# Optimization experiments

Measured on AMD Instinct MI355X. Metric: run time of the kernel, lower is better.

The kernel has to match this reference:

```python
"""Hybrid decoder trunk: 4 pre-RMSNorm residual layers, each with one parallel-head-group token-mixing
sub-layer (forgetting attention | causal Conformer convolution module | HGRN2 gated linear recurrence)
and a dense SwiGLU FFN, followed by a final RMSNorm.

Inputs:  x (BATCH, SEQ, D_MODEL) float32 plus per-layer parameters stacked on a leading DEPTH axis.
Output:  (BATCH, SEQ, D_MODEL).
"""
import jax, jax.numpy as jnp
from jax import lax

D_MODEL = 1024
BATCH = 4
SEQ = 8192
DEPTH = 4

HEAD_DIM = 64
ATT_HEADS = 6
D_ATT = ATT_HEADS * HEAD_DIM
D_CONV = 256
CONV_WIDTH = 31
HGRN_HEADS = 6
D_HGRN = HGRN_HEADS * HEAD_DIM
D_MIX = D_ATT + D_CONV + D_HGRN
D_FF = -(-8 * D_MODEL // (3 * 256)) * 256
Q_BLOCK = 128
CHUNK = 64
IN_SIZES = (D_ATT, D_ATT, D_ATT, ATT_HEADS, 2 * D_CONV, D_HGRN, D_HGRN, D_HGRN, D_HGRN)
D_IN = D_ATT * 3 + ATT_HEADS + 2 * D_CONV + D_HGRN * 4
RMS_EPS = 1e-6
LN_EPS = 1e-5


def _split_points():
    pts, acc = [], 0
    for s in IN_SIZES[:-1]:
        acc += s
        pts.append(acc)
    return pts


def _rmsnorm(x, g):
    xf = x.astype(jnp.float32)
    y = xf * lax.rsqrt(jnp.mean(xf * xf, axis=-1, keepdims=True) + RMS_EPS)
    return (y * g.astype(jnp.float32)).astype(x.dtype)


def _layernorm(x, g, b):
    xf = x.astype(jnp.float32)
    mu = jnp.mean(xf, axis=-1, keepdims=True)
    xc = xf - mu
    var = jnp.mean(xc * xc, axis=-1, keepdims=True)
    y = xc * lax.rsqrt(var + LN_EPS)
    return (y * g.astype(jnp.float32) + b.astype(jnp.float32)).astype(x.dtype)


def _heads(t, n):
    B, T, _ = t.shape
    return t.reshape(B, T, n, -1).transpose(0, 2, 1, 3)


def _merge(t):
    B, H, T, Dh = t.shape
    return t.transpose(0, 2, 1, 3).reshape(B, T, H * Dh)


def forgetting_attention(q, k, v, log_f):
    """FoX: softmax(q.k/sqrt(d) + c_t - c_s) with c = cumsum(log f), causal, 128-query blocks.
    q, k, v: (B, H, T, Dh); log_f: (B, H, T) float32."""
    B, H, T, Dh = q.shape
    nb = T // Q_BLOCK
    c = jnp.cumsum(log_f.astype(jnp.float32), axis=-1)
    qb = q.reshape(B, H, nb, Q_BLOCK, Dh).transpose(2, 0, 1, 3, 4)
    cb = c.reshape(B, H, nb, Q_BLOCK).transpose(2, 0, 1, 3)
    kpos = jnp.arange(T)
    scale = HEAD_DIM ** -0.5

    def one_block(args):
        i, q_i, c_i = args
        s = jnp.einsum('bhqd,bhkd->bhqk', q_i, k).astype(jnp.float32) * scale
        s = s + (c_i[..., :, None] - c[..., None, :])
        qpos = i * Q_BLOCK + jnp.arange(Q_BLOCK)
        causal = kpos[None, :] <= qpos[:, None]
        s = jnp.where(causal, s, -jnp.inf)
        p = jax.nn.softmax(s, axis=-1).astype(v.dtype)
        return jnp.einsum('bhqk,bhkd->bhqd', p, v)

    o = lax.map(one_block, (jnp.arange(nb), qb, cb))
    return o.transpose(1, 2, 0, 3, 4).reshape(B, H, T, Dh)


def conformer_conv(u, conv_w, conv_b, ln_g, ln_b):
    """Causal Conformer convolution module body: GLU -> depthwise conv (width 31, left-padded)
    -> LayerNorm over channels -> swish. u: (B, T, 2*D_CONV) pointwise-projected input.
    The closing pointwise projection is this group's block of the shared output projection."""
    a, gate = jnp.split(u, 2, axis=-1)
    h = a * jax.nn.sigmoid(gate)
    h = lax.conv_general_dilated(
        h, conv_w[:, None, :], window_strides=(1,), padding=[(CONV_WIDTH - 1, 0)],
        dimension_numbers=('NWC', 'WIO', 'NWC'), feature_group_count=D_CONV) + conv_b
    h = _layernorm(h, ln_g, ln_b)
    return jax.nn.silu(h)


def hgrn2_recurrence(q, k, v, log_f):
    """S_t = diag(f_t) S_{t-1} + k_t^T v_t,  o_t = q_t S_t, chunkwise (intra-chunk pairwise decays,
    inter-chunk state carried by lax.scan). q, k, log_f: (B, H, T, Dk); v: (B, H, T, Dv); float32."""
    B, H, T, Dk = q.shape
    Dv = v.shape[-1]
    nc = T // CHUNK

    def to_chunks(t):
        return t.reshape(B, H, nc, CHUNK, t.shape[-1]).transpose(2, 0, 1, 3, 4)

    tri = jnp.tril(jnp.ones((CHUNK, CHUNK), dtype=bool))

    def step(S, inp):
        q_c, k_c, v_c, g_c = inp
        b = jnp.cumsum(g_c, axis=-2)
        diff = b[..., :, None, :] - b[..., None, :, :]
        decay = jnp.exp(jnp.where(tri[:, :, None], diff, -jnp.inf))
        a = jnp.einsum('bhtd,bhtsd,bhsd->bhts', q_c, decay, k_c)
        o = (jnp.einsum('bhts,bhsv->bhtv', a, v_c)
             + jnp.einsum('bhtd,bhdv->bhtv', q_c * jnp.exp(b), S))
        b_end = b[..., -1:, :]
        S = (jnp.exp(b_end[..., 0, :])[..., None] * S
             + jnp.einsum('bhsd,bhsv->bhdv', k_c * jnp.exp(b_end - b), v_c))
        return S, o

    S0 = jnp.zeros((B, H, Dk, Dv), jnp.float32)
    _, o = lax.scan(step, S0, (to_chunks(q), to_chunks(k), to_chunks(v), to_chunks(log_f)))
    return o.transpose(1, 2, 0, 3, 4).reshape(B, H, T, Dv)


def setup_inputs(seed: int = 0) -> dict:
    key = jax.random.key(seed)
    ks = jax.random.split(key, 16)
    f32 = jnp.float32

    def nrm(k, shape, scale):
        return jax.random.normal(k, shape, f32) * scale

    res_scale = (2 * DEPTH) ** -0.5
    return {
        "x": nrm(ks[0], (BATCH, SEQ, D_MODEL), 1.0),
        "norm_mix_g": 1.0 + nrm(ks[1], (DEPTH, D_MODEL), 0.02),
        "w_in": nrm(ks[2], (DEPTH, D_MODEL, D_IN), D_MODEL ** -0.5),
        "fgate_b": 2.0 + nrm(ks[3], (DEPTH, ATT_HEADS), 0.1),
        "conv_w": nrm(ks[4], (DEPTH, CONV_WIDTH, D_CONV), CONV_WIDTH ** -0.5),
        "conv_b": nrm(ks[5], (DEPTH, D_CONV), 0.02),
        "conv_ln_g": 1.0 + nrm(ks[6], (DEPTH, D_CONV), 0.02),
        "conv_ln_b": nrm(ks[7], (DEPTH, D_CONV), 0.02),
        "hgrn_lb_logits": nrm(ks[8], (DEPTH, D_HGRN), 0.5),
        "hgrn_norm_g": 1.0 + nrm(ks[9], (DEPTH, HEAD_DIM), 0.02),
        "w_out": nrm(ks[10], (DEPTH, D_MIX, D_MODEL), D_MIX ** -0.5 * res_scale),
        "norm_ffn_g": 1.0 + nrm(ks[11], (DEPTH, D_MODEL), 0.02),
        "w_ffn_in": nrm(ks[12], (DEPTH, D_MODEL, 2 * D_FF), D_MODEL ** -0.5),
        "w_ffn_out": nrm(ks[13], (DEPTH, D_FF, D_MODEL), D_FF ** -0.5 * res_scale),
        "norm_final_g": 1.0 + nrm(ks[14], (D_MODEL,), 0.02),
    }


def reference(x, norm_mix_g, w_in, fgate_b, conv_w, conv_b, conv_ln_g, conv_ln_b,
              hgrn_lb_logits, hgrn_norm_g, w_out, norm_ffn_g, w_ffn_in, w_ffn_out, norm_final_g):
    f32 = jnp.float32
    lb_all = jnp.cumsum(jax.nn.softmax(hgrn_lb_logits.astype(f32), axis=0), axis=0)
    lb_all = lb_all - lb_all[0:1]
    split_pts = _split_points()

    for l in range(DEPTH):
        h = _rmsnorm(x, norm_mix_g[l])
        z = h @ w_in[l]
        q_a, k_a, v_a, f_a, c_in, q_h, f_h, i_h, g_h = jnp.split(z, split_pts, axis=-1)

        log_fa = jax.nn.log_sigmoid(f_a.astype(f32) + fgate_b[l].astype(f32)).transpose(0, 2, 1)
        att = _merge(forgetting_attention(_heads(q_a, ATT_HEADS), _heads(k_a, ATT_HEADS),
                                          _heads(v_a, ATT_HEADS), log_fa))

        cnv = conformer_conv(c_in, conv_w[l], conv_b[l], conv_ln_g[l], conv_ln_b[l])

        lb = lb_all[l]
        f = lb + (1.0 - lb) * jax.nn.sigmoid(f_h.astype(f32))
        o_h = hgrn2_recurrence(_heads(q_h.astype(f32), HGRN_HEADS), _heads(1.0 - f, HGRN_HEADS),
                               _heads(i_h.astype(f32), HGRN_HEADS), _heads(jnp.log(f), HGRN_HEADS))
        o_h = _rmsnorm(o_h, hgrn_norm_g[l])
        hg = _merge(o_h).astype(x.dtype) * jax.nn.silu(g_h)

        mix = jnp.concatenate([att.astype(x.dtype), cnv.astype(x.dtype), hg], axis=-1) @ w_out[l]
        x = x + mix

        h = _rmsnorm(x, norm_ffn_g[l])
        gate, up = jnp.split(h @ w_ffn_in[l], 2, axis=-1)
        x = x + (jax.nn.silu(gate) * up) @ w_ffn_out[l]

    return _rmsnorm(x, norm_final_g)
```

## Files before the change

### kernel.hip

```cpp
#include <hip/hip_runtime.h>
#include <hip/hip_cooperative_groups.h>
#include <cstdio>
#include <cstdint>
namespace cg = cooperative_groups;
__device__ __forceinline__ int opaque_tid() { int t = threadIdx.x; asm volatile("" : "+v"(t)); return t; }
namespace pg8 {
#define PG8_LAS __attribute__((address_space(3)))
typedef unsigned short bf16_t;
typedef short bf16x8 __attribute__((ext_vector_type(8)));
typedef float f32x4 __attribute__((ext_vector_type(4)));
typedef unsigned u32x4 __attribute__((ext_vector_type(4)));
constexpr int BM = 256, BK = 64, HALF = 128, HTB = HALF * BK * 2  , STAGE_BYTES = 8 * HTB, NXCD = 8, WGM = 8;

__host__ __device__ __forceinline__ int lds_byte(int r, int c) { const int st = (r >> 4) * 2 + (c >> 5), rr = r & 15, cc = c & 31, ob = rr * 64 + cc * 2; return st * 1024 + (ob ^ (((ob >> 9) & 1) << 5)); }
__host__ __device__ __forceinline__ void stage_rc(int b, int& R, int& C) { const int st = b / 1024, sb = b % 1024, swz = sb ^ (((sb >> 9) & 1) << 5); R = (st >> 1) * 16 + swz / 64; C = (st & 1) * 32 + (swz % 64) / 2; }
__host__ __device__ __forceinline__ int perm32(int rho) { const int n = rho >> 4, i = rho & 15; return 8 * (i >> 2) + 4 * n + (i & 3); }

struct Unit { int pm, pn; };
struct Gemm { const bf16_t* A; const bf16_t* Bt; int M, N, K; };

struct StaticOrder {
    int nM, nN, nwg, G, c;
    __host__ __device__ void init(int M, int N, int G_, int c_) { nM = M / BM; nN = N / BM; nwg = nM * nN; G = G_; c = c_; }
    __host__ __device__ bool next(int i, Unit& u) const {
// ... 177 lines not shown
__device__ __forceinline__ float row_rstd(const float* ssq, int row, int fq) {
    const f32x4 p = *(const f32x4*)(ssq + (size_t)row * 16 + 4 * fq);
    float s = (p[0] + p[1]) + (p[2] + p[3]); s += __shfl_xor(s, 16); s += __shfl_xor(s, 32);
    return rsqrtf(s * (1.0f / D) + 1e-6f);
}
struct EpiIn {
    static constexpr bool PERM = true, AFTER_DRAIN = false;
    bf16_t* Z; float* ZF; const float* ssq;
    __device__ __forceinline__ void operator()(const pg8::f32x4 (&acc)[2][2][4][2], const pg8::Unit& u, int wr, int wc, int fr, int fq) const {
        const int row0 = u.pm * 256 + wr * 64 + fr, col0 = u.pn * 256 + wc * 32 + 8 * fq;
#pragma unroll
        for (int ai = 0; ai < 2; ++ai)
#pragma unroll
            for (int m = 0; m < 4; ++m) {
                const int row = row0 + ai * 128 + m * 16; const float rs = row_rstd(ssq, row, fq);
#pragma unroll
                for (int bj = 0; bj < 2; ++bj) {
                    const f32x4 v0 = acc[ai][bj][m][0] * rs, v1 = acc[ai][bj][m][1] * rs; const int c = col0 + bj * 128;
                    if (u.pn < 11) { u32x4 w; w.x = cvtpk(v0[0], v0[1]); w.y = cvtpk(v0[2], v0[3]); w.z = cvtpk(v1[0], v1[1]); w.w = cvtpk(v1[2], v1[3]); *(u32x4*)(Z + (size_t)row * ZP + c) = w; }
                    else { float* p = ZF + (size_t)row * ZFP + (c - 2816); *(f32x4*)p = v0; *(f32x4*)(p + 4) = v1; }
                }
            }
    }
};
struct EpiRes {
    static constexpr bool PERM = true, AFTER_DRAIN = false;
    const float* base; float* out; bf16_t* xb; float* ssq;
    __device__ __forceinline__ void operator()(const pg8::f32x4 (&acc)[2][2][4][2], const pg8::Unit& u, int wr, int wc, int fr, int fq) const {
        const int row0 = u.pm * 256 + wr * 64 + fr, col0 = u.pn * 256 + wc * 32 + 8 * fq;
#pragma unroll
        for (int ai = 0; ai < 2; ++ai)
#pragma unroll
            for (int m = 0; m < 4; ++m) {
                const int row = row0 + ai * 128 + m * 16; float q = 0.f;
#pragma unroll
                for (int bj = 0; bj < 2; ++bj) {
                    const size_t off = (size_t)row * D + col0 + bj * 128;
                    const f32x4 v0 = acc[ai][bj][m][0] + *(const f32x4*)(base + off), v1 = acc[ai][bj][m][1] + *(const f32x4*)(base + off + 4);
                    *(f32x4*)(out + off) = v0; *(f32x4*)(out + off + 4) = v1;
                    u32x4 w; w.x = cvtpk(v0[0], v0[1]); w.y = cvtpk(v0[2], v0[3]); w.z = cvtpk(v1[0], v1[1]); w.w = cvtpk(v1[2], v1[3]); *(u32x4*)(xb + off) = w;
                    q += (v0[0] * v0[0] + v0[1] * v0[1]) + (v0[2] * v0[2] + v0[3] * v0[3]) + (v1[0] * v1[0] + v1[1] * v1[1]) + (v1[2] * v1[2] + v1[3] * v1[3]);
                }
                q += __shfl_xor(q, 16); q += __shfl_xor(q, 32);
                if (fq == 0) ssq[(size_t)row * 16 + u.pn * 4 + wc] = q;
            }
    }
};
struct EpiGlu {
    static constexpr bool PERM = true, AFTER_DRAIN = false;
    bf16_t* H; const float* ssq;
    __device__ __forceinline__ void operator()(const pg8::f32x4 (&acc)[2][2][4][2], const pg8::Unit& u, int wr, int wc, int fr, int fq) const {
        const int row0 = u.pm * 256 + wr * 64 + fr, col0 = u.pn * 128 + wc * 32 + 8 * fq;
#pragma unroll
        for (int ai = 0; ai < 2; ++ai)
#pragma unroll
            for (int m = 0; m < 4; ++m) {
                const int row = row0 + ai * 128 + m * 16; const float rs = row_rstd(ssq, row, fq);
                float hv[8];
#pragma unroll
                for (int n = 0; n < 2; ++n)
#pragma unroll
                    for (int e = 0; e < 4; ++e) { const float g = acc[ai][0][m][n][e] * rs, up = acc[ai][1][m][n][e] * rs; hv[n * 4 + e] = siluf_(g) * up; }
                u32x4 w; w.x = cvtpk(hv[0], hv[1]); w.y = cvtpk(hv[2], hv[3]); w.z = cvtpk(hv[4], hv[5]); w.w = cvtpk(hv[6], hv[7]);
                *(u32x4*)(H + (size_t)row * DFF + col0) = w;
            }
    }
};
__device__ __forceinline__ int map_win(int n) {
    if (n < 1152) return n;
    if (n < 1158) return 3200 + (n - 1152);
    if (n < 1670) return Z_CV + (n - 1158);
    if (n < 2054) return Z_QH + (n - 1670);
    if (n < 2438) return 2816 + (n - 2054);
    if (n < 2822) return Z_IH + (n - 2438);
    return Z_GH + (n - 2822);
}
template <int MODE>
__device__ __forceinline__ void transpose_item(const float* W, int K, int N, bf16_t* WT, const float* gs, LAS float* scr, int item, int lane) {
    const int nblk = (N + 31) / 32, kb = item / nblk, nb = item % nblk, k0 = 64 * kb, n0 = 32 * nb;
    const int nn = n0 + (lane & 31);
#pragma unroll 8
    for (int i = 0; i < 32; ++i) { const int kk = 2 * i + (lane >> 5); float v = (nn < N) ? W[(size_t)(k0 + kk) * N + nn] : 0.f; if (gs) v *= gs[k0 + kk]; scr[kk * 33 + (lane & 31)] = v; }
    asm volatile("s_waitcnt lgkmcnt(0)" ::: "memory");
    const int c = lane & 7;
#pragma unroll
    for (int j = 0; j < 4; ++j) {
        const int nl = (lane >> 3) + 8 * j, n = n0 + nl; const LAS float* s = scr + (8 * c) * 33 + nl;
        if (n < N) {
            int row; float sc = 1.f;
            if (MODE == 0) { row = map_win(n); if (n < 384) sc = QSCALE; }
            else if (MODE == 2) { row = (n < DFF) ? ((n >> 7) * 256 + (n & 127)) : ((((n - DFF) >> 7) * 256) + 128 + ((n - DFF) & 127)); }
            else row = n;
            u32x4 o; o.x = cvtpk(s[0 * 33] * sc, s[1 * 33] * sc); o.y = cvtpk(s[2 * 33] * sc, s[3 * 33] * sc); o.z = cvtpk(s[4 * 33] * sc, s[5 * 33] * sc); o.w = cvtpk(s[6 * 33] * sc, s[7 * 33] * sc);
            *(u32x4*)(WT + (size_t)row * K + k0 + 8 * c) = o;
        }
    }
    asm volatile("s_waitcnt lgkmcnt(0)" ::: "memory");
}
__device__ __forceinline__ void prologue(const Args& a, LAS unsigned char* lds, int G, int bx) {
    const int tid = opaque_tid(), lane = tid & 63, wid = __builtin_amdgcn_readfirstlane(tid >> 6), gw = bx * 8 + wid, NGW = G * 8;
    LAS float* scr = (LAS float*)(lds + wid * 16384);
    constexpr int I_IN = 16 * 101, I_OUT = 16 * 32, I_FI = 16 * 176, I_FO = 44 * 32, I_L = I_IN + I_OUT + I_FI + I_FO;
    for (int it = gw; it < DEPTH * I_L; it += NGW) {
        const int l = it / I_L; int r = it % I_L;
        if (r < I_IN) { transpose_item<0>(a.w_in + (size_t)l * D * DIN, D, DIN, (bf16_t*)(a.ws + WS_WIN) + (size_t)l * NIN * D, a.norm_mix_g + l * D, scr, r, lane); continue; } r -= I_IN;
        if (r < I_OUT) { transpose_item<1>(a.w_out + (size_t)l * D * D, D, D, (bf16_t*)(a.ws + WS_WOUT) + (size_t)l * D * D, nullptr, scr, r, lane); continue; } r -= I_OUT;
        if (r < I_FI) { transpose_item<2>(a.w_ffn_in + (size_t)l * D * NFF, D, NFF, (bf16_t*)(a.ws + WS_WFI) + (size_t)l * NFF * D, a.norm_ffn_g + l * D, scr, r, lane); continue; } r -= I_FI;
        transpose_item<1>(a.w_ffn_out + (size_t)l * DFF * D, DFF, D, (bf16_t*)(a.ws + WS_WFO) + (size_t)l * D * DFF, nullptr, scr, r, lane);
    }
    bf16_t* xb = (bf16_t*)(a.ws + WS_XB); float* ssq = (float*)(a.ws + WS_SSQ);
    for (int m = gw; m < M; m += NGW) {
        const f32x4* xr = (const f32x4*)(a.x + (size_t)m * D) + lane; float s = 0.f;
        u32x2* o8 = (u32x2*)(xb + (size_t)m * D) + lane;
#pragma unroll
        for (int j = 0; j < 4; ++j) { const f32x4 v = xr[64 * j]; s += (v[0] * v[0] + v[1] * v[1]) + (v[2] * v[2] + v[3] * v[3]); u32x2 w; w.x = cvtpk(v[0], v[1]); w.y = cvtpk(v[2], v[3]); o8[64 * j] = w; }
        s = wave_sum(s);
        if (lane < 16) ssq[(size_t)m * 16 + lane] = (lane == 0) ? s : 0.f;
    }
}
__device__ __forceinline__ void final_norm(const Args& a, int G, int bx) {
    const int tid = opaque_tid(), lane = tid & 63, wid = __builtin_amdgcn_readfirstlane(tid >> 6), gw = bx * 8 + wid, NGW = G * 8;
    for (int m = gw; m < M; m += NGW) {
        f32x4* xr = (f32x4*)(a.out + (size_t)m * D) + lane; const f32x4* gr = (const f32x4*)a.norm_final_g + lane;
        f32x4 v[4]; float s = 0.f;
#pragma unroll
        for (int j = 0; j < 4; ++j) { v[j] = xr[64 * j]; s += (v[j][0] * v[j][0] + v[j][1] * v[j][1]) + (v[j][2] * v[j][2] + v[j][3] * v[j][3]); }
        const float rs = rsqrtf(wave_sum(s) * (1.f / D) + 1e-6f);
#pragma unroll
        for (int j = 0; j < 4; ++j) xr[64 * j] = v[j] * rs * gr[64 * j];
    }
}

__device__ __forceinline__ void attn_prep(LAS unsigned char* L, const bf16_t* Z, const float* ZF, const float* fgb, float* cs, float* kpm, int bh) {
    const int tid = opaque_tid(), lane = tid & 63, wid = tid >> 6, b = bh / 6, h = bh % 6;
    LAS float* wtot = (LAS float*)L;
    LAS float* tm = (LAS float*)(L + 64);
    LAS float* tl = (LAS float*)(L + 64 + 2048);
    const float fb = fgb[h];
    float lf[16]; float s = 0.f;
    const size_t r0 = (size_t)b * T + 16 * tid;
#pragma unroll
    for (int i = 0; i < 16; ++i) { const float x = ZF[(r0 + i) * ZFP + ZF_FA + h] + fb; lf[i] = fminf(x, 0.f) - log1pf(__expf(-fabsf(x))); s += lf[i]; }
    float inc = s;
#pragma unroll
    for (int o = 1; o < 64; o <<= 1) { const float t = __shfl_up(inc, o); if (lane >= o) inc += t; }
    if (lane == 63) wtot[wid] = inc;
    float mx = 0.f;
#pragma unroll 4
    for (int i = 0; i < 16; ++i) {
        const u32x4* kp = (const u32x4*)(Z + (r0 + i) * ZP + Z_KA + h * 64); float n2 = 0.f;
#pragma unroll
        for (int c = 0; c < 8; ++c) { const u32x4 w = kp[c];
#pragma unroll
            for (int e = 0; e < 4; ++e) { const float lo = bflo(w[e]), hi = bfhi(w[e]); n2 += lo * lo + hi * hi; } }
        mx = fmaxf(mx, n2);
    }
    tm[tid] = mx;
    __syncthreads();
    float run = inc - s;
    for (int w = 0; w < wid; ++w) run += wtot[w];
#pragma unroll
    for (int i = 0; i < 16; ++i) { run += lf[i]; cs[(size_t)bh * T + 16 * tid + i] = run; }
    if (tid < 128) tl[tid] = fmaxf(fmaxf(tm[4 * tid], tm[4 * tid + 1]), fmaxf(tm[4 * tid + 2], tm[4 * tid + 3]));
    __syncthreads();
    if (tid < 128) { float p = 0.f; for (int i = 0; i <= tid; ++i) p = fmaxf(p, tl[i]); kpm[bh * 128 + tid] = p; }
    __syncthreads();
}

constexpr int AK_STR = 144, AV_STR = 192, AK_BYTES = 64 * AK_STR, AV_BYTES = 64 * AV_STR, A_VOFF = 2 * AK_BYTES, A_BOFF = A_VOFF + 2 * AV_BYTES, A_VOTE = A_BOFF + 512;
__device__ __forceinline__ void attn_unit(LAS unsigned char* L, const bf16_t* Z, const float* cs, const float* kpm, bf16_t* MIX, int bh, int qb) {
    const int tid = opaque_tid(), lane = tid & 63, r32 = lane & 31, hi = lane >> 5; const int wid = __builtin_amdgcn_readfirstlane(tid >> 6);
    const int b = bh / 6, h = bh % 6; const size_t rowbase = (size_t)b * T; const int q0 = qb * 256, t0 = q0 + wid * 32;
    bf16x8 qr[4];
    { const bf16_t* Qp = Z + (rowbase + t0 + r32) * ZP + Z_QA + h * 64 + hi * 8;
#pragma unroll
      for (int d0 = 0; d0 < 4; ++d0) qr[d0] = *(const bf16x8*)(Qp + d0 * 16); }
    float qn2 = 0.f;
#pragma unroll
    for (int d0 = 0; d0 < 4; ++d0)
#pragma unroll
        for (int e = 0; e < 8; ++e) { const float v = bf2f((unsigned short)qr[d0][e]); qn2 += v * v; }
    qn2 += __shfl_xor(qn2, 32);
    const float qn = sqrtf(qn2) * 1.001f;
    const float* csb = cs + (size_t)bh * T; const float cref = csb[q0];
    const int srow = tid >> 3, sch = tid & 7;
    const bf16_t* Kg = Z + rowbase * ZP + Z_KA + h * 64 + sch * 8; const bf16_t* Vg = Z + rowbase * ZP + Z_VA + h * 64 + sch * 8;
    int j = (q0 + 256) / 64 - 1;
    u32x4 kreg = *(const u32x4*)(Kg + (size_t)(64 * j + srow) * ZP), vreg = *(const u32x4*)(Vg + (size_t)(64 * j + srow) * ZP);
    float cval = (tid < 64) ? csb[64 * j + tid] : 0.f;
    *(LAS u32x4*)(L + srow * AK_STR + sch * 16) = kreg; *(LAS u32x4*)(L + A_VOFF + srow * AV_STR + sch * 16) = vreg;
    if (tid < 64) ((LAS float*)(L + A_BOFF))[tid] = (cref - cval) * LOG2E;
    __syncthreads();
    float m = -1e30f, l = 0.f; f32x16 o[2]; o[0] = f32x16{}; o[1] = f32x16{};
    int buf = 0;
    const int tq = (lane & 15) >> 2, tp = lane & 3, tg1 = (lane >> 4) & 1;
    for (;;) {
        const bool more = j > 0;
        if (more) { kreg = *(const u32x4*)(Kg + (size_t)(64 * (j - 1) + srow) * ZP); vreg = *(const u32x4*)(Vg + (size_t)(64 * (j - 1) + srow) * ZP); cval = (tid < 64) ? csb[64 * (j - 1) + tid] : 0.f; }
        const int k0 = 64 * j;
        if (k0 <= t0 + 31) {
            const LAS unsigned char* Kb = L + buf * AK_BYTES; const LAS unsigned char* Vb = L + A_VOFF + buf * AV_BYTES;
            const LAS float* kbp = (const LAS float*)(L + A_BOFF + buf * 256) + 4 * hi;
            f32x16 p0, p1;
#pragma unroll
            for (int i = 0; i < 4; ++i) { const f32x4 ta = *(const LAS f32x4*)(kbp + 8 * i), tb = *(const LAS f32x4*)(kbp + 32 + 8 * i);
#pragma unroll
                for (int e = 0; e < 4; ++e) { p0[4 * i + e] = ta[e]; p1[4 * i + e] = tb[e]; } }
#pragma unroll
            for (int d0 = 0; d0 < 4; ++d0) {
                const bf16x8 a0 = *(const LAS bf16x8*)(Kb + r32 * AK_STR + d0 * 32 + hi * 16), a1 = *(const LAS bf16x8*)(Kb + (32 + r32) * AK_STR + d0 * 32 + hi * 16);
                p0 = __builtin_amdgcn_mfma_f32_32x32x16_bf16(a0, qr[d0], p0, 0, 0, 0); p1 = __builtin_amdgcn_mfma_f32_32x32x16_bf16(a1, qr[d0], p1, 0, 0, 0);
            }
            if (k0 + 63 > t0) { const int tt = t0 + r32;
#pragma unroll
                for (int r = 0; r < 16; ++r) { const int kv = k0 + crow(r, hi); if (kv > tt) p0[r] = -INFINITY; if (kv + 32 > tt) p1[r] = -INFINITY; } }
            float mx = fmaxf(p0[0], p1[0]);
#pragma unroll
            for (int r = 1; r < 16; ++r) mx = fmaxf(mx, fmaxf(p0[r], p1[r]));
            mx = fmaxf(mx, __shfl_xor(mx, 32));
            const float mnew = fmaxf(m, mx), alpha = __builtin_amdgcn_exp2f(m - mnew);
            float sum = 0.f;
#pragma unroll
            for (int r = 0; r < 16; ++r) { p0[r] = __builtin_amdgcn_exp2f(p0[r] - mnew); p1[r] = __builtin_amdgcn_exp2f(p1[r] - mnew); sum += p0[r] + p1[r]; }
            l = l * alpha + sum; m = mnew;
#pragma unroll
            for (int r = 0; r < 16; ++r) { o[0][r] *= alpha; o[1][r] *= alpha; }
            u32x4 pw[4];
#pragma unroll
            for (int e = 0; e < 4; ++e) { pw[0][e] = cvtpk(p0[2 * e], p0[2 * e + 1]); pw[1][e] = cvtpk(p0[8 + 2 * e], p0[9 + 2 * e]); pw[2][e] = cvtpk(p1[2 * e], p1[2 * e + 1]); pw[3][e] = cvtpk(p1[8 + 2 * e], p1[9 + 2 * e]); }
#pragma unroll
            for (int dh = 0; dh < 2; ++dh)
#pragma unroll
                for (int s = 0; s < 4; ++s) {
                    const LAS unsigned char* ap = Vb + (16 * s + 4 * hi + tq) * AV_STR + (32 * dh + 16 * tg1 + 4 * tp) * 2;
                    const bf16x8 vf = cat8(trread(ap), trread(ap + 8 * AV_STR));
                    o[dh] = __builtin_amdgcn_mfma_f32_32x32x16_bf16(vf, __builtin_bit_cast(bf16x8, pw[s]), o[dh], 0, 0, 0);
                }
        }
        if (more) {
            const int nb = buf ^ 1;
            *(LAS u32x4*)(L + nb * AK_BYTES + srow * AK_STR + sch * 16) = kreg; *(LAS u32x4*)(L + A_VOFF + nb * AV_BYTES + srow * AV_STR + sch * 16) = vreg;
            if (tid < 64) ((LAS float*)(L + A_BOFF + nb * 256))[tid] = (cref - cval) * LOG2E;
            const float kmax = sqrtf(kpm[bh * 128 + j - 1]) * 1.001f, bmax = (cref - csb[64 * (j - 1) + 63]) * LOG2E;
            const int vote = __all((qn * kmax + bmax - m) < -170.f);
            if (lane == 0) ((LAS int*)(L + A_VOTE + nb * 32))[wid] = vote;
        }
        __syncthreads();
        if (!more) break;
        { const LAS int* vp = (const LAS int*)(L + A_VOTE + (buf ^ 1) * 32); int all = 1;
#pragma unroll
          for (int w = 0; w < 8; ++w) all &= vp[w];
          if (all) break; }
        --j; buf ^= 1;
    }
    l += __shfl_xor(l, 32);
    const float inv = 1.0f / l;
    bf16_t* Op = MIX + (rowbase + t0 + r32) * D + MIX_ATT + h * 64;
#pragma unroll
    for (int dh = 0; dh < 2; ++dh)
#pragma unroll
        for (int g = 0; g < 4; ++g) { u32x2 w; w.x = cvtpk(o[dh][4 * g] * inv, o[dh][4 * g + 1] * inv); w.y = cvtpk(o[dh][4 * g + 2] * inv, o[dh][4 * g + 3] * inv); *(u32x2*)(Op + 32 * dh + 8 * g + 4 * hi) = w; }
    __syncthreads();
}

__device__ __forceinline__ void conv_item(LAS unsigned char* L, const bf16_t* Z, const float* cw, const float* cb, const float* lg, const float* lb, bf16_t* MIX, int item) {
    const int tid = opaque_tid(), lane = tid & 63, wid = tid >> 6; const int b = item >> 8, t0 = (item & 255) * 32; const size_t rowbase = (size_t)b * T;
    LAS float* hs = (LAS float*)L;
    LAS float* ob = (LAS float*)(L + 62 * 1024);
    for (int ci = tid; ci < 62 * 32; ci += 512) {
        const int r = ci >> 5, ch = ci & 31, t = t0 - 30 + r; f32x4 h0 = {0.f, 0.f, 0.f, 0.f}, h1 = h0;
        if (t >= 0) { const bf16_t* p = Z + (rowbase + t) * ZP + Z_CV + ch * 8; const u32x4 av = *(const u32x4*)p, gv = *(const u32x4*)(p + 256);
#pragma unroll
            for (int e = 0; e < 2; ++e) { h0[2 * e] = bflo(av[e]) * sigmoidf_(bflo(gv[e])); h0[2 * e + 1] = bfhi(av[e]) * sigmoidf_(bfhi(gv[e])); h1[2 * e] = bflo(av[2 + e]) * sigmoidf_(bflo(gv[2 + e])); h1[2 * e + 1] = bfhi(av[2 + e]) * sigmoidf_(bfhi(gv[2 + e])); } }
        *(LAS f32x4*)(hs + r * 256 + ch * 8) = h0; *(LAS f32x4*)(hs + r * 256 + ch * 8 + 4) = h1;
    }
    __syncthreads();
    { const int c = tid & 255, half = tid >> 8; float w[31];
#pragma unroll
      for (int jj = 0; jj < 31; ++jj) w[jj] = cw[jj * 256 + c];
      const float bias = cb[c];
      for (int tt = 0; tt < 16; ++tt) { const int tl = 16 * half + tt; float acc = bias;
#pragma unroll
          for (int jj = 0; jj < 31; ++jj) acc += w[jj] * hs[(tl + jj) * 256 + c];
          ob[tl * 256 + c] = acc; } }
    __syncthreads();
    { const f32x4 g4 = *(const f32x4*)(lg + 4 * lane), b4 = *(const f32x4*)(lb + 4 * lane);
#pragma unroll
      for (int k = 0; k < 4; ++k) { const int tl = 4 * wid + k; const f32x4 v = *(const LAS f32x4*)(ob + tl * 256 + 4 * lane);
          const float mu = wave_sum((v[0] + v[1]) + (v[2] + v[3])) * (1.f / 256.f); const f32x4 d = v - mu;
          const float var = wave_sum((d[0] * d[0] + d[1] * d[1]) + (d[2] * d[2] + d[3] * d[3])) * (1.f / 256.f); const float rs = rsqrtf(var + 1e-5f);
          const f32x4 y = d * rs * g4 + b4; u32x2 w; w.x = cvtpk(siluf_(y[0]), siluf_(y[1])); w.y = cvtpk(siluf_(y[2]), siluf_(y[3]));
          *(u32x2*)(MIX + (rowbase + t0 + tl) * D + MIX_CNV + 4 * lane) = w; } }
    __syncthreads();
}
__device__ __forceinline__ void hgrn_load_v(LAS unsigned char* vimg, const bf16_t* Z, size_t R0, int hh, int lane) {
#pragma unroll
    for (int it = 0; it < 8; ++it) { const int idx = it * 64 + lane, row = idx >> 3, ch = idx & 7; *(LAS u32x4*)(vimg + row * 128 + ch * 16) = *(const u32x4*)(Z + (R0 + row) * ZP + Z_IH + hh * 64 + ch * 8); }
}
__device__ __forceinline__ void hgrn_elem(float z, float lb, float oml, float& kk, float& g) {
    const float ez = __expf(-fabsf(z)), r = fast_rcp(1.f + ez), sp = r, sn = ez * r;
    const float sg = z >= 0.f ? sp : sn, oms = z >= 0.f ? sn : sp;
    const float f = fmaxf(lb + oml * sg, 1e-30f); kk = oml * oms; g = __logf(f);
}
__device__ __forceinline__ void hgrn_a(LAS unsigned char* Lw, bf16_t* Z, const float* ZF, bf16_t* KT, const float* lbl, int layer, float* UT, float* EM, float* EE, int item, int lane) {
    const int c = item & 127, bhh = item >> 7, hh = bhh % 6, b = bhh / 6;
    const size_t R0 = (size_t)b * T + 64 * c; const int col = hh * 64 + lane;
    float lb;
    { float lg[4], mx = -1e30f;
#pragma unroll
      for (int i = 0; i < 4; ++i) { lg[i] = lbl[i * 384 + col]; mx = fmaxf(mx, lg[i]); }
      float se = 0.f, num = 0.f;
#pragma unroll
      for (int i = 0; i < 4; ++i) { const float e = __expf(lg[i] - mx); se += e; if (i >= 1 && i <= layer) num += e; }
      lb = num / se; }
    const float oml = 1.f - lb;
    LAS unsigned char* kimg = Lw; LAS unsigned char* vimg = Lw + 8192;
    hgrn_load_v(vimg, Z, R0, hh, lane);
    float nb = 0.f;
#pragma unroll 1
    for (int bt = 0; bt < 2; ++bt) {
        const int base = 16 - 16 * bt; float zv[16]; unsigned short qv[16];
#pragma unroll
        for (int i = 0; i < 16; ++i) { zv[i] = ZF[(R0 + base + i) * ZFP + ZF_FH + col]; qv[i] = Z[(R0 + base + i) * ZP + Z_QH + col]; }
#pragma unroll
        for (int i = 15; i >= 0; --i) { const int t = base + i; float kk, g; hgrn_elem(zv[i], lb, oml, kk, g);
            const unsigned short qt = f2bf(bf2f(qv[i]) * __expf(-nb)), kt = f2bf(kk * __expf(nb));
            Z[(R0 + t) * ZP + Z_QH + col] = qt; KT[(R0 + t) * 384 + col] = kt; *(LAS unsigned short*)(kimg + t * 128 + lane * 2) = kt; nb += g; }
    }
    float fa = 0.f;
#pragma unroll 1
    for (int bt = 0; bt < 2; ++bt) {
        const int base = 32 + 16 * bt; float zv[16]; unsigned short qv[16];
#pragma unroll
        for (int i = 0; i < 16; ++i) { zv[i] = ZF[(R0 + base + i) * ZFP + ZF_FH + col]; qv[i] = Z[(R0 + base + i) * ZP + Z_QH + col]; }
#pragma unroll
        for (int i = 0; i < 16; ++i) { const int t = base + i; float kk, g; hgrn_elem(zv[i], lb, oml, kk, g); fa += g;
            const unsigned short qt = f2bf(bf2f(qv[i]) * __expf(fa)), kt = f2bf(kk * __expf(-fa));
            Z[(R0 + t) * ZP + Z_QH + col] = qt; KT[(R0 + t) * 384 + col] = kt; *(LAS unsigned short*)(kimg + t * 128 + lane * 2) = kt; }
    }
    EM[(size_t)item * 64 + lane] = __expf(nb); EE[(size_t)item * 64 + lane] = __expf(nb + fa);
    const float usc = __expf(fa);
    asm volatile("s_waitcnt lgkmcnt(0)" ::: "memory");
    const int tq = (lane & 15) >> 2, tp = lane & 3, tg1 = (lane >> 4) & 1, hi = lane >> 5, r32 = lane & 31;
#pragma unroll
    for (int vh = 0; vh < 2; ++vh)
#pragma unroll
        for (int dh = 0; dh < 2; ++dh) {
            f32x16 acc = f32x16{};
#pragma unroll
            for (int st = 0; st < 4; ++st) {
                const LAS unsigned char* ap = vimg + (16 * st + 8 * hi + tq) * 128 + (32 * vh + 16 * tg1 + 4 * tp) * 2;
                const LAS unsigned char* bp = kimg + (16 * st + 8 * hi + tq) * 128 + (32 * dh + 16 * tg1 + 4 * tp) * 2;
                acc = __builtin_amdgcn_mfma_f32_32x32x16_bf16(cat8(trread(ap), trread(ap + 4 * 128)), cat8(trread(bp), trread(bp + 4 * 128)), acc, 0, 0, 0);
            }
            const float sc = __shfl(usc, 32 * dh + r32);
#pragma unroll
            for (int r = 0; r < 16; ++r) UT[(size_t)item * 4096 + (32 * vh + crow(r, hi)) * 64 + 32 * dh + r32] = acc[r] * sc;
        }
    asm volatile("s_waitcnt lgkmcnt(0)" ::: "memory");
}
__device__ __forceinline__ void hgrn_scan(const float* UT, const float* EM, const float* EE, bf16_t* SP, int item) {
    const int bhh = item >> 3, seg = item & 7, e = seg * 512 + opaque_tid(), dk = e & 63;
    float S = 0.f;
#pragma unroll 1
    for (int c0 = 0; c0 < 128; c0 += 8) {
        float u[8], em[8], ee[8];
#pragma unroll
        for (int i = 0; i < 8; ++i) { const size_t it = (size_t)bhh * 128 + c0 + i; u[i] = UT[it * 4096 + e]; em[i] = EM[it * 64 + dk]; ee[i] = EE[it * 64 + dk]; }
#pragma unroll
        for (int i = 0; i < 8; ++i) { const size_t it = (size_t)bhh * 128 + c0 + i; SP[it * 4096 + e] = f2bf(em[i] * S); S = ee[i] * S + u[i]; }
    }
}
__device__ __forceinline__ void hgrn_o(LAS unsigned char* Lw, const bf16_t* Z, const bf16_t* KT, const bf16_t* SP, const float* ng, bf16_t* MIX, int item, int lane) {
    const int c = item & 127, bhh = item >> 7, hh = bhh % 6, b = bhh / 6;
    const size_t R0 = (size_t)b * T + 64 * c;
    const int tq = (lane & 15) >> 2, tp = lane & 3, tg1 = (lane >> 4) & 1, hi = lane >> 5, r32 = lane & 31;
    LAS unsigned char* vimg = Lw;
    hgrn_load_v(vimg, Z, R0, hh, lane);
    asm volatile("s_waitcnt lgkmcnt(0)" ::: "memory");
#pragma unroll 1
    for (int tau = 0; tau < 2; ++tau) {
        bf16x8 qf[4];
        { const bf16_t* qp = Z + (R0 + 32 * tau + r32) * ZP + Z_QH + hh * 64 + 8 * hi;
#pragma unroll
          for (int st = 0; st < 4; ++st) qf[st] = *(const bf16x8*)(qp + 16 * st); }
        f32x16 X[2];
#pragma unroll
        for (int sh = 0; sh < 2; ++sh) { X[sh] = f32x16{}; const bf16_t* kp = KT + (R0 + 32 * sh + r32) * 384 + hh * 64 + 8 * hi;
#pragma unroll
            for (int st = 0; st < 4; ++st) X[sh] = __builtin_amdgcn_mfma_f32_32x32x16_bf16(*(const bf16x8*)(kp + 16 * st), qf[st], X[sh], 0, 0, 0); }
        const int t = 32 * tau + r32;
#pragma unroll
        for (int sh = 0; sh < 2; ++sh)
#pragma unroll
            for (int r = 0; r < 16; ++r) if (32 * sh + crow(r, hi) > t) X[sh][r] = 0.f;
        u32x4 pw[4];
#pragma unroll
        for (int e = 0; e < 4; ++e) { pw[0][e] = cvtpk(X[0][2 * e], X[0][2 * e + 1]); pw[1][e] = cvtpk(X[0][8 + 2 * e], X[0][9 + 2 * e]); pw[2][e] = cvtpk(X[1][2 * e], X[1][2 * e + 1]); pw[3][e] = cvtpk(X[1][8 + 2 * e], X[1][9 + 2 * e]); }
        f32x16 Y[2];
#pragma unroll
        for (int vh = 0; vh < 2; ++vh) { Y[vh] = f32x16{};
#pragma unroll
            for (int st = 0; st < 4; ++st) { const LAS unsigned char* ap = vimg + (16 * st + 4 * hi + tq) * 128 + (32 * vh + 16 * tg1 + 4 * tp) * 2;
                Y[vh] = __builtin_amdgcn_mfma_f32_32x32x16_bf16(cat8(trread(ap), trread(ap + 8 * 128)), __builtin_bit_cast(bf16x8, pw[st]), Y[vh], 0, 0, 0); }
            const bf16_t* sp = SP + ((size_t)item * 64 + 32 * vh + r32) * 64 + 8 * hi;
#pragma unroll
            for (int ds = 0; ds < 4; ++ds) Y[vh] = __builtin_amdgcn_mfma_f32_32x32x16_bf16(*(const bf16x8*)(sp + 16 * ds), qf[ds], Y[vh], 0, 0, 0); }
        float ss = 0.f;
#pragma unroll
        for (int r = 0; r < 16; ++r) ss += Y[0][r] * Y[0][r] + Y[1][r] * Y[1][r];
        ss += __shfl_xor(ss, 32);
        const float rs = rsqrtf(ss * (1.f / 64.f) + 1e-6f);
        const size_t R = R0 + t;
#pragma unroll
        for (int vh = 0; vh < 2; ++vh)
#pragma unroll
            for (int g4 = 0; g4 < 4; ++g4) { const int v0 = 32 * vh + 8 * g4 + 4 * hi;
                const u32x2 gw = *(const u32x2*)(Z + R * ZP + Z_GH + hh * 64 + v0); const f32x4 n4 = *(const f32x4*)(ng + v0);
                const float y0 = Y[vh][4 * g4] * rs * n4[0] * siluf_(bflo(gw.x)), y1 = Y[vh][4 * g4 + 1] * rs * n4[1] * siluf_(bfhi(gw.x));
                const float y2 = Y[vh][4 * g4 + 2] * rs * n4[2] * siluf_(bflo(gw.y)), y3 = Y[vh][4 * g4 + 3] * rs * n4[3] * siluf_(bfhi(gw.y));
                u32x2 w; w.x = cvtpk(y0, y1); w.y = cvtpk(y2, y3); *(u32x2*)(MIX + R * D + MIX_HG + hh * 64 + v0) = w; }
    }
    asm volatile("s_waitcnt lgkmcnt(0)" ::: "memory");
}

__global__ void __launch_bounds__(512, 2) fwd_megakernel(Args a) {
    extern __shared__ __attribute__((aligned(16))) unsigned char lds_raw[];
    cg::grid_group grid = cg::this_grid();
    LAS unsigned char* lds = (LAS unsigned char*)lds_raw;
    const int G = gridDim.x, bx = blockIdx.x;
    unsigned char* ws = a.ws;
    bf16_t* win_t = (bf16_t*)(ws + WS_WIN); bf16_t* wout_t = (bf16_t*)(ws + WS_WOUT); bf16_t* wfi_t = (bf16_t*)(ws + WS_WFI); bf16_t* wfo_t = (bf16_t*)(ws + WS_WFO);
    bf16_t* Z = (bf16_t*)(ws + WS_Z); bf16_t* H = Z; float* ZF = (float*)(ws + WS_ZF); bf16_t* SP = (bf16_t*)(ws + WS_ZF);
    bf16_t* XB = (bf16_t*)(ws + WS_XB); float* UT = (float*)(ws + WS_XB); bf16_t* MIX = (bf16_t*)(ws + WS_MIX); bf16_t* KT = (bf16_t*)(ws + WS_KT);
    float* SSQ = (float*)(ws + WS_SSQ); float* CS = (float*)(ws + WS_CS); float* KPM = (float*)(ws + WS_KPM); float* EM = (float*)(ws + WS_EM); float* EE = (float*)(ws + WS_EE);

#ifndef SKIP_P
    prologue(a, lds, G, bx);
#endif
    grid.sync();
#pragma unroll 1
    for (int l = 0; l < DEPTH; ++l) {
#ifndef SKIP_A
        { pg8::Gemm g{XB, win_t + (size_t)l * NIN * D, M, NIN, D}; pg8::StaticOrder S; S.init(M, NIN, G, bx); EpiIn E{Z, ZF, SSQ};
          pg8::gemm_phase<EpiIn, pg8::StaticOrder, true, true>(lds, g, S, E); }
#endif
        grid.sync();
#ifndef SKIP_B
        for (int it = bx; it < 24 + 1024; it += G) {
            if (it < 24) attn_prep(lds, Z, ZF, a.fgate_b + l * 6, CS, KPM, it);
            else conv_item(lds, Z, a.conv_w + (size_t)l * 31 * 256, a.conv_b + l * 256, a.conv_ln_g + l * 256, a.conv_ln_b + l * 256, MIX, it - 24);
        }
        __syncthreads();
        { const int tid = opaque_tid(), lane = tid & 63, wid = __builtin_amdgcn_readfirstlane(tid >> 6);
          for (int it = bx * 8 + wid; it < NHITEM; it += G * 8) hgrn_a(lds + wid * 16384, Z, ZF, KT, a.lb_logits, l, UT, EM, EE, it, lane); }
#endif
        grid.sync();
#ifndef SKIP_C
        for (int it = bx; it < 192; it += G) hgrn_scan(UT, EM, EE, SP, it);
        for (int i = 0;; ++i) {
            const int pos = i * G + ((i & 1) ? (G - 1 - bx) : bx); if (pos >= 768) break;
            attn_unit(lds, Z, CS, KPM, MIX, pos % 24, 31 - pos / 24);
        }
#endif
        grid.sync();
#ifndef SKIP_D
        { const int tid = opaque_tid(), lane = tid & 63, wid = __builtin_amdgcn_readfirstlane(tid >> 6);
          for (int it = bx * 8 + wid; it < NHITEM; it += G * 8) hgrn_o(lds + wid * 16384, Z, KT, SP, a.hgrn_norm_g + l * 64, MIX, it, lane); }
#endif
        grid.sync();
#ifndef SKIP_E
        { pg8::Gemm g{MIX, wout_t + (size_t)l * D * D, M, D, D}; pg8::StaticOrder S; S.init(M, D, G, bx); EpiRes E{l == 0 ? a.x : a.out, a.out, XB, SSQ};
          pg8::gemm_phase<EpiRes, pg8::StaticOrder, true, true>(lds, g, S, E); }
#endif
        grid.sync();
#ifndef SKIP_F
        { pg8::Gemm g{XB, wfi_t + (size_t)l * NFF * D, M, NFF, D}; pg8::StaticOrder S; S.init(M, NFF, G, bx); EpiGlu E{H, SSQ};
          pg8::gemm_phase<EpiGlu, pg8::StaticOrder, true, true>(lds, g, S, E); }
#endif
        grid.sync();
#ifndef SKIP_G
        { pg8::Gemm g{H, wfo_t + (size_t)l * D * DFF, M, D, DFF}; pg8::StaticOrder S; S.init(M, D, G, bx); EpiRes E{a.out, a.out, XB, SSQ};
          pg8::gemm_phase<EpiRes, pg8::StaticOrder, true, true>(lds, g, S, E); }
#endif
        grid.sync();
    }
#ifndef SKIP_N
    final_norm(a, G, bx);
#endif
}

extern "C" void kernel_launch(void* const* d_in, const int* in_sizes, int n_in, void* d_out, int out_size, void* d_ws, size_t ws_size, hipStream_t stream) {
    static int grid = 0;
    if (grid == 0) {
        if (n_in != 15 || out_size != M * D || ws_size < WS_END) { fprintf(stderr, "kernel_launch: unexpected problem (n_in %d out %d ws %zu)\n", n_in, out_size, ws_size); grid = -1; return; }
        int dev = 0, cus = 0, per = 0;
        hipGetDevice(&dev); hipDeviceGetAttribute(&cus, hipDeviceAttributeMultiprocessorCount, dev);
        hipFuncSetAttribute((const void*)fwd_megakernel, hipFuncAttributeMaxDynamicSharedMemorySize, LDS_BYTES);
        if (hipOccupancyMaxActiveBlocksPerMultiprocessor(&per, (const void*)fwd_megakernel, 512, LDS_BYTES) != hipSuccess || per < 1) { fprintf(stderr, "kernel_launch: occupancy query gave %d\n", per); per = 1; }
        (void)hipGetLastError();
        grid = cus * per;
        fprintf(stderr, "kernel_launch: grid %d (cus %d x %d), ws %zu\n", grid, cus, per, ws_size);
    }
    if (grid < 0) return;
    Args a{};
    a.x = (const float*)d_in[0]; a.norm_mix_g = (const float*)d_in[1]; a.w_in = (const float*)d_in[2]; a.fgate_b = (const float*)d_in[3]; a.conv_w = (const float*)d_in[4];
    a.conv_b = (const float*)d_in[5]; a.conv_ln_g = (const float*)d_in[6]; a.conv_ln_b = (const float*)d_in[7]; a.lb_logits = (const float*)d_in[8]; a.hgrn_norm_g = (const float*)d_in[9];
    a.w_out = (const float*)d_in[10]; a.norm_ffn_g = (const float*)d_in[11]; a.w_ffn_in = (const float*)d_in[12]; a.w_ffn_out = (const float*)d_in[13]; a.norm_final_g = (const float*)d_in[14];
    a.out = (float*)d_out; a.ws = (unsigned char*)d_ws;
    void* args[] = {&a};
    hipError_t e = hipLaunchCooperativeKernel((const void*)fwd_megakernel, dim3(grid), dim3(512), args, LDS_BYTES, stream);
    if (e != hipSuccess) fprintf(stderr, "kernel_launch: cooperative launch failed: %s (grid %d)\n", hipGetErrorString(e), grid);
}
```

Baseline: 6.206 ms.

## Replace grid.sync with hierarchical per-XCD atomic barrier and route scaled q via MIX

Replaces the cooperative-groups grid.sync between megakernel phases with a two-level barrier. Blocks first arrive on per-XCD counters, then one representative per XCD arrives on a top-level counter, with spin timeouts as a safety net. This aims to cut the cost of device-wide synchronisation across the chiplets. Separately, the HGRN scaled q is now written into the MIX buffer slot rather than back into Z, and hgrn_o reads it from there. REP_* and XSYNC macros are also added for repeat/profiling experiments; they default to 1 and 0. The custom barrier risks subtle memory-ordering or deadlock issues, and the timeout path could silently break correctness.

Result: faster. 5.682 ms (-8.4%).

```diff
diff --git a/kernel.hip b/kernel.hip
--- a/kernel.hip
+++ b/kernel.hip
@@ -503,7 +503,7 @@
     const float sg = z >= 0.f ? sp : sn, oms = z >= 0.f ? sn : sp;
     const float f = fmaxf(lb + oml * sg, 1e-30f); kk = oml * oms; g = __logf(f);
 }
-__device__ __forceinline__ void hgrn_a(LAS unsigned char* Lw, bf16_t* Z, const float* ZF, bf16_t* KT, const float* lbl, int layer, float* UT, float* EM, float* EE, int item, int lane) {
+__device__ __forceinline__ void hgrn_a(LAS unsigned char* Lw, const bf16_t* Z, bf16_t* MIX, const float* ZF, bf16_t* KT, const float* lbl, int layer, float* UT, float* EM, float* EE, int item, int lane) {
     const int c = item & 127, bhh = item >> 7, hh = bhh % 6, b = bhh / 6;
     const size_t R0 = (size_t)b * T + 64 * c; const int col = hh * 64 + lane;
     float lb;
@@ -526,7 +526,7 @@
 #pragma unroll
         for (int i = 15; i >= 0; --i) { const int t = base + i; float kk, g; hgrn_elem(zv[i], lb, oml, kk, g);
             const unsigned short qt = f2bf(bf2f(qv[i]) * __expf(-nb)), kt = f2bf(kk * __expf(nb));
-            Z[(R0 + t) * ZP + Z_QH + col] = qt; KT[(R0 + t) * 384 + col] = kt; *(LAS unsigned short*)(kimg + t * 128 + lane * 2) = kt; nb += g; }
+            MIX[(R0 + t) * D + MIX_HG + col] = qt; KT[(R0 + t) * 384 + col] = kt; *(LAS unsigned short*)(kimg + t * 128 + lane * 2) = kt; nb += g; }
     }
     float fa = 0.f;
 #pragma unroll 1
@@ -537,7 +537,7 @@
 #pragma unroll
         for (int i = 0; i < 16; ++i) { const int t = base + i; float kk, g; hgrn_elem(zv[i], lb, oml, kk, g); fa += g;
             const unsigned short qt = f2bf(bf2f(qv[i]) * __expf(fa)), kt = f2bf(kk * __expf(-fa));
-            Z[(R0 + t) * ZP + Z_QH + col] = qt; KT[(R0 + t) * 384 + col] = kt; *(LAS unsigned short*)(kimg + t * 128 + lane * 2) = kt; }
+            MIX[(R0 + t) * D + MIX_HG + col] = qt; KT[(R0 + t) * 384 + col] = kt; *(LAS unsigned short*)(kimg + t * 128 + lane * 2) = kt; }
     }
     EM[(size_t)item * 64 + lane] = __expf(nb); EE[(size_t)item * 64 + lane] = __expf(nb + fa);
     const float usc = __expf(fa);
@@ -582,7 +582,7 @@
 #pragma unroll 1
     for (int tau = 0; tau < 2; ++tau) {
         bf16x8 qf[4];
-        { const bf16_t* qp = Z + (R0 + 32 * tau + r32) * ZP + Z_QH + hh * 64 + 8 * hi;
+        { const bf16_t* qp = MIX + (R0 + 32 * tau + r32) * D + MIX_HG + hh * 64 + 8 * hi;
 #pragma unroll
           for (int st = 0; st < 4; ++st) qf[st] = *(const bf16x8*)(qp + 16 * st); }
         f32x16 X[2];
@@ -625,11 +625,100 @@
     asm volatile("s_waitcnt lgkmcnt(0)" ::: "memory");
 }
 
+#define XB_TMO      128
+#define XB_XCNT(j)  (256  + 64 * (j))
+#define XB_XSUB(j)  (1280 + 64 * (j))
+#define XB_XGEN(j)  (2304 + 64 * (j))
+#define XB_TOP      3328
+#define XB_TOPGEN   3392
+#define XCD_BAR_WORDS 3456
+#define XB_SPIN_CAP (1u << 18)
+
+__device__ __forceinline__ unsigned xb_ld(unsigned* p)              { return __hip_atomic_load(p, __ATOMIC_RELAXED, __HIP_MEMORY_SCOPE_AGENT); }
+__device__ __forceinline__ unsigned xb_add(unsigned* p, unsigned v) { return __hip_atomic_fetch_add(p, v, __ATOMIC_RELAXED, __HIP_MEMORY_SCOPE_AGENT); }
+__device__ __forceinline__ unsigned xb_xcc_id() { return (unsigned)__builtin_amdgcn_s_getreg((3 << 11) | 20) & 0xFu; }
+#define XB_SPIN(cond, bar) do { unsigned _sp = 0; while (cond) { __builtin_amdgcn_s_sleep(1); \
+    if ((++_sp & 255u) == 0u) { if (xb_ld(&(bar)[XB_TMO])) break; if (_sp > XB_SPIN_CAP) { atomicAdd(&(bar)[XB_TMO], 1u); break; } } } } while (0)
+
+struct XcdBarrier {
+    unsigned* bar; unsigned x;
+    volatile LAS unsigned* st;
+};
+
+__device__ __forceinline__ XcdBarrier xcd_barrier_post(unsigned* bar, volatile LAS unsigned* st) {
+    XcdBarrier b; b.bar = bar; b.x = xb_xcc_id(); b.st = st;
+    if (threadIdx.x == 0) (void)xb_add(&bar[XB_XCNT(b.x)], 1u);
+    return b;
+}
+__device__ __forceinline__ void xcd_barrier_complete(unsigned* bar, unsigned x, unsigned& nloc, unsigned& nx) {
+    const unsigned G = gridDim.x * gridDim.y * gridDim.z;
+    unsigned sum, cnt, mine, sp = 0u;
+    for (;;) {
+        sum = 0u; cnt = 0u; mine = 0u;
+#pragma unroll
+        for (unsigned j = 0; j < 16; ++j) { const unsigned c = xb_ld(&bar[XB_XCNT(j)]); sum += c; cnt += (c > 0u) ? 1u : 0u; mine = (j == x) ? c : mine; }
+        if (sum == G) break;
+        __builtin_amdgcn_s_sleep(1);
+        if ((++sp & 255u) == 0u) { if (xb_ld(&bar[XB_TMO])) break; if (sp > XB_SPIN_CAP) { atomicAdd(&bar[XB_TMO], 1u); break; } }
+    }
+    nloc = mine > 0u ? mine : 1u; nx = cnt > 0u ? cnt : 1u;
+}
+
+__device__ __forceinline__ void xcd_barrier(const XcdBarrier& b) {
+    asm volatile("s_waitcnt vmcnt(0)" ::: "memory");
+    __syncthreads();
+    if (threadIdx.x == 0) {
+        unsigned* bar = b.bar;
+        __builtin_amdgcn_s_waitcnt(0);
+        unsigned nloc = b.st[0], nx = b.st[1];
+        if (nloc == 0u) { xcd_barrier_complete(bar, b.x, nloc, nx); b.st[0] = nloc; b.st[1] = nx; }
+        const unsigned old = xb_add(&bar[XB_XSUB(b.x)], 1u);
+        const unsigned gen = old / nloc;
+        if (old + 1u == (gen + 1u) * nloc) {
+            __builtin_amdgcn_fence(__ATOMIC_RELEASE, "agent");
+            asm volatile("s_waitcnt vmcnt(0)" ::: "memory");
+            const unsigned og = xb_add(&bar[XB_TOP], 1u);
+            const unsigned tg = og / nx;
+            if (og + 1u == (tg + 1u) * nx) xb_add(&bar[XB_TOPGEN], 1u);
+            else XB_SPIN(xb_ld(&bar[XB_TOPGEN]) == tg, bar);
+            __builtin_amdgcn_fence(__ATOMIC_ACQUIRE, "agent");
+            xb_add(&bar[XB_XGEN(b.x)], 1u);
+            asm volatile("s_waitcnt vmcnt(0)" ::: "memory");
+        } else {
+            XB_SPIN(xb_ld(&bar[XB_XGEN(b.x)]) == gen, bar);
+            __builtin_amdgcn_fence(__ATOMIC_ACQUIRE, "agent");
+            asm volatile("s_waitcnt vmcnt(0)" ::: "memory");
+        }
+    }
+    __syncthreads();
+}
+
+#ifndef REP_A
+#define REP_A 1
+#endif
+#ifndef REP_C
+#define REP_C 1
+#endif
+#ifndef REP_D
+#define REP_D 1
+#endif
+#ifndef REP_F
+#define REP_F 1
+#endif
+#ifndef REP_B
+#define REP_B 1
+#endif
+#ifndef XSYNC
+#define XSYNC 0
+#endif
 __global__ void __launch_bounds__(512, 2) fwd_megakernel(Args a) {
     extern __shared__ __attribute__((aligned(16))) unsigned char lds_raw[];
     cg::grid_group grid = cg::this_grid();
     LAS unsigned char* lds = (LAS unsigned char*)lds_raw;
     const int G = gridDim.x, bx = blockIdx.x;
+    volatile LAS unsigned* MISC = (volatile LAS unsigned*)(lds + LDS_BYTES - 64);
+    if (threadIdx.x < 16) MISC[threadIdx.x] = 0u;
+    if (bx == 0) for (int u = threadIdx.x; u < XCD_BAR_WORDS; u += 512) ((unsigned*)a.ws)[u] = 0u;
     unsigned char* ws = a.ws;
     bf16_t* win_t = (bf16_t*)(ws + WS_WIN); bf16_t* wout_t = (bf16_t*)(ws + WS_WOUT); bf16_t* wfi_t = (bf16_t*)(ws + WS_WFI); bf16_t* wfo_t = (bf16_t*)(ws + WS_WFO);
     bf16_t* Z = (bf16_t*)(ws + WS_Z); bf16_t* H = Z; float* ZF = (float*)(ws + WS_ZF); bf16_t* SP = (bf16_t*)(ws + WS_ZF);
@@ -640,51 +729,61 @@
     prologue(a, lds, G, bx);
 #endif
     grid.sync();
+    const XcdBarrier xbar = xcd_barrier_post((unsigned*)a.ws, MISC);
+#define GSYNC() xcd_barrier(xbar)
 #pragma unroll 1
     for (int l = 0; l < DEPTH; ++l) {
 #ifndef SKIP_A
+        for (int rep = 0; rep < REP_A; ++rep)
         { pg8::Gemm g{XB, win_t + (size_t)l * NIN * D, M, NIN, D}; pg8::StaticOrder S; S.init(M, NIN, G, bx); EpiIn E{Z, ZF, SSQ};
           pg8::gemm_phase<EpiIn, pg8::StaticOrder, true, true>(lds, g, S, E); }
 #endif
-        grid.sync();
+        GSYNC();
 #ifndef SKIP_B
+        for (int rep = 0; rep < REP_B; ++rep) {
         for (int it = bx; it < 24 + 1024; it += G) {
             if (it < 24) attn_prep(lds, Z, ZF, a.fgate_b + l * 6, CS, KPM, it);
             else conv_item(lds, Z, a.conv_w + (size_t)l * 31 * 256, a.conv_b + l * 256, a.conv_ln_g + l * 256, a.conv_ln_b + l * 256, MIX, it - 24);
         }
         __syncthreads();
         { const int tid = opaque_tid(), lane = tid & 63, wid = __builtin_amdgcn_readfirstlane(tid >> 6);
-          for (int it = bx * 8 + wid; it < NHITEM; it += G * 8) hgrn_a(lds + wid * 16384, Z, ZF, KT, a.lb_logits, l, UT, EM, EE, it, lane); }
-#endif
-        grid.sync();
+          for (int it = bx * 8 + wid; it < NHITEM; it += G * 8) hgrn_a(lds + wid * 16384, Z, MIX, ZF, KT, a.lb_logits, l, UT, EM, EE, it, lane); }
+        __syncthreads(); }
+#endif
+        GSYNC();
 #ifndef SKIP_C
+        for (int rep = 0; rep < REP_C; ++rep) {
         for (int it = bx; it < 192; it += G) hgrn_scan(UT, EM, EE, SP, it);
         for (int i = 0;; ++i) {
             const int pos = i * G + ((i & 1) ? (G - 1 - bx) : bx); if (pos >= 768) break;
             attn_unit(lds, Z, CS, KPM, MIX, pos % 24, 31 - pos / 24);
         }
-#endif
-        grid.sync();
+        }
+        for (int xs = 0; xs < XSYNC; ++xs) GSYNC();
+#endif
+        GSYNC();
 #ifndef SKIP_D
+        for (int rep = 0; rep < REP_D; ++rep)
         { const int tid = opaque_tid(), lane = tid & 63, wid = __builtin_amdgcn_readfirstlane(tid >> 6);
           for (int it = bx * 8 + wid; it < NHITEM; it += G * 8) hgrn_o(lds + wid * 16384, Z, KT, SP, a.hgrn_norm_g + l * 64, MIX, it, lane); }
 #endif
-        grid.sync();
+        GSYNC();
 #ifndef SKIP_E
         { pg8::Gemm g{MIX, wout_t + (size_t)l * D * D, M, D, D}; pg8::StaticOrder S; S.init(M, D, G, bx); EpiRes E{l == 0 ? a.x : a.out, a.out, XB, SSQ};
           pg8::gemm_phase<EpiRes, pg8::StaticOrder, true, true>(lds, g, S, E); }
 #endif
-        grid.sync();
+        GSYNC();
 #ifndef SKIP_F
+        for (int rep = 0; rep < REP_F; ++rep)
         { pg8::Gemm g{XB, wfi_t + (size_t)l * NFF * D, M, NFF, D}; pg8::StaticOrder S; S.init(M, NFF, G, bx); EpiGlu E{H, SSQ};
           pg8::gemm_phase<EpiGlu, pg8::StaticOrder, true, true>(lds, g, S, E); }
 #endif
-        grid.sync();
+        GSYNC();
 #ifndef SKIP_G
         { pg8::Gemm g{H, wfo_t + (size_t)l * D * DFF, M, D, DFF}; pg8::StaticOrder S; S.init(M, D, G, bx); EpiRes E{a.out, a.out, XB, SSQ};
           pg8::gemm_phase<EpiRes, pg8::StaticOrder, true, true>(lds, g, S, E); }
 #endif
-        grid.sync();
+        GSYNC();
     }
 #ifndef SKIP_N
     final_norm(a, G, bx);
```
